# Kernel tuning notes

Hardware: AMD Instinct MI355X
Metric: run time of the kernel (lower is better)

The kernel has to match this reference:

```python
"""Hybrid bidirectional encoder trunk (DEPTH post-norm layers) applied to two request groups with shared weights.

Each layer: adaLN-modulated input -> one combined input projection whose columns are split into
(a) differential-attention heads (rotary, two softmax maps per head, learned lambda, headwise RMSNorm)
and (b) Fourier channel groups (real part of orthonormal 2-D DFT over (positions, group channels),
then a per-group linear map); outputs concatenated -> one output projection -> gated DeepNorm
post-LayerNorm residual; then an adaLN-modulated dense SwiGLU FFN with the same residual rule.

Inputs: x_prompt (BATCH, SEQ, D_MODEL), x_sample (DEC_BATCH, DEC_SEQ, D_MODEL),
        c_prompt (BATCH, D_MODEL), c_sample (DEC_BATCH, D_MODEL), weights stacked over DEPTH.
Outputs: (y_prompt (BATCH, SEQ, D_MODEL), y_sample (DEC_BATCH, DEC_SEQ, D_MODEL)).
"""
import math
import jax, jax.numpy as jnp
from jax import lax

D_MODEL = 1024
BATCH = 16
SEQ = 2048
DEPTH = 1
DEC_BATCH = 2
DEC_SEQ = 16384

N_ATTN_HEADS = 4
QK_DIM = 64
V_DIM = 2 * QK_DIM
ATTN_WIDTH = N_ATTN_HEADS * V_DIM
QK_WIDTH = N_ATTN_HEADS * 2 * QK_DIM
N_FOURIER_GROUPS = 4
FOURIER_GROUP_DIM = 128
FOURIER_WIDTH = N_FOURIER_GROUPS * FOURIER_GROUP_DIM
MIX_WIDTH = ATTN_WIDTH + FOURIER_WIDTH
IN_WIDTH = 2 * QK_WIDTH + ATTN_WIDTH + FOURIER_WIDTH
D_FF = -(-8 * D_MODEL // (3 * 256)) * 256
ROPE_THETA = 10000.0
Q_BLOCK = 128
LN_EPS = 1e-5
ALPHA = (2 * DEPTH) ** 0.25
BETA = (8 * DEPTH) ** -0.25
N_MOD = 6


def _layer_norm(x):
    xf = x.astype(jnp.float32)
    mu = xf.mean(-1, keepdims=True)
    var = jnp.square(xf - mu).mean(-1, keepdims=True)
    return ((xf - mu) * lax.rsqrt(var + LN_EPS)).astype(x.dtype)


def _rms_norm(x):
    xf = x.astype(jnp.float32)
    return (xf * lax.rsqrt(jnp.mean(xf * xf, -1, keepdims=True) + LN_EPS)).astype(x.dtype)


def _rope_tables(seq):
    inv = ROPE_THETA ** (-jnp.arange(0, QK_DIM, 2, dtype=jnp.float32) / QK_DIM)
    ang = jnp.arange(seq, dtype=jnp.float32)[:, None] * inv[None, :]
    return jnp.cos(ang), jnp.sin(ang)


def _apply_rope(x, cos, sin):
    c = cos[None, :, None, None, :]
    s = sin[None, :, None, None, :]
    x1, x2 = jnp.split(x.astype(jnp.float32), 2, axis=-1)
    return jnp.concatenate([x1 * c - x2 * s, x2 * c + x1 * s], axis=-1).astype(x.dtype)


def _diff_attention(q, k, v, lam):
    b, s = q.shape[0], q.shape[1]
    nb = s // Q_BLOCK
    scale = QK_DIM ** -0.5
    qb = q.reshape(b, nb, Q_BLOCK, N_ATTN_HEADS, 2, QK_DIM).transpose(1, 0, 2, 3, 4, 5)

    def block(qi):
        sc = jnp.einsum('bqhcd,bkhcd->bhcqk', qi, k, preferred_element_type=jnp.float32) * scale
        p = jax.nn.softmax(sc, axis=-1)
        w = p[:, :, 0] - lam * p[:, :, 1]
        return jnp.einsum('bhqk,bkhd->bqhd', w.astype(v.dtype), v)

    o = lax.map(block, qb)
    return o.transpose(1, 0, 2, 3, 4).reshape(b, s, N_ATTN_HEADS, V_DIM)


def _fourier_mix(u, w_f):
    b, s, _ = u.shape
    ug = u.reshape(b, s, N_FOURIER_GROUPS, FOURIER_GROUP_DIM).astype(jnp.float32)
    f = jnp.fft.fft2(ug, axes=(1, 3), norm='ortho').real.astype(u.dtype)
    return jnp.einsum('bsgc,gcd->bsgd', f, w_f).reshape(b, s, FOURIER_WIDTH)


def _layer(x, c, l, w_ada, b_ada, w_in, lambda_q1, lambda_k1, lambda_q2, lambda_k2, subln_g,
           w_fourier, w_out, ln1_g, ln1_b, w_gate, w_up, w_down, ln2_g, ln2_b):
    b, s, _ = x.shape
    lambda_init = 0.8 - 0.6 * math.exp(-0.3 * l)
    mod = jnp.einsum('bd,de->be', jax.nn.silu(c), w_ada[l]) + b_ada[l]
    sh1, sc1, g1, sh2, sc2, g2 = jnp.split(mod[:, None, :], N_MOD, axis=-1)

    h = _layer_norm(x) * (1 + sc1) + sh1
    proj = jnp.einsum('bsd,de->bse', h, w_in[l])
    q, k, v, u = jnp.split(proj, [QK_WIDTH, 2 * QK_WIDTH, 2 * QK_WIDTH + ATTN_WIDTH], axis=-1)
    cos, sin = _rope_tables(s)
    q = _apply_rope(q.reshape(b, s, N_ATTN_HEADS, 2, QK_DIM), cos, sin)
    k = _apply_rope(k.reshape(b, s, N_ATTN_HEADS, 2, QK_DIM), cos, sin)
    v = v.reshape(b, s, N_ATTN_HEADS, V_DIM)
    lam = (jnp.exp(jnp.sum(lambda_q1[l].astype(jnp.float32) * lambda_k1[l].astype(jnp.float32)))
           - jnp.exp(jnp.sum(lambda_q2[l].astype(jnp.float32) * lambda_k2[l].astype(jnp.float32)))
           + lambda_init)
    o = _diff_attention(q, k, v, lam)
    o = _rms_norm(o) * subln_g[l] * (1 - lambda_init)
    f = _fourier_mix(u, w_fourier[l])
    mixed = jnp.concatenate([o.reshape(b, s, ATTN_WIDTH), f], axis=-1)
    mix_out = jnp.einsum('bse,ed->bsd', mixed, w_out[l])
    x = _layer_norm(ALPHA * x + (1 + g1) * mix_out) * ln1_g[l] + ln1_b[l]

    h = _layer_norm(x) * (1 + sc2) + sh2
    a = jax.nn.silu(jnp.einsum('bsd,df->bsf', h, w_gate[l])) * jnp.einsum('bsd,df->bsf', h, w_up[l])
    ffn = jnp.einsum('bsf,fd->bsd', a, w_down[l])
    x = _layer_norm(ALPHA * x + (1 + g2) * ffn) * ln2_g[l] + ln2_b[l]
    return x


def setup_inputs(seed: int = 0) -> dict:
    key = jax.random.key(seed)
    ks = jax.random.split(key, 24)
    nrm = lambda k, shape, s: jax.random.normal(k, shape, jnp.float32) * s
    w_in = nrm(ks[4], (DEPTH, D_MODEL, IN_WIDTH), D_MODEL ** -0.5)
    v_scale = jnp.concatenate([jnp.ones((2 * QK_WIDTH,), jnp.float32),
                               jnp.full((ATTN_WIDTH,), BETA, jnp.float32),
                               jnp.ones((FOURIER_WIDTH,), jnp.float32)])
    w_in = w_in * v_scale
    return {
        'x_prompt': nrm(ks[0], (BATCH, SEQ, D_MODEL), 1.0),
        'x_sample': nrm(ks[1], (DEC_BATCH, DEC_SEQ, D_MODEL), 1.0),
        'c_prompt': nrm(ks[2], (BATCH, D_MODEL), 1.0),
        'c_sample': nrm(ks[3], (DEC_BATCH, D_MODEL), 1.0),
        'w_ada': nrm(ks[5], (DEPTH, D_MODEL, N_MOD * D_MODEL), 0.1 * D_MODEL ** -0.5),
        'b_ada': nrm(ks[6], (DEPTH, N_MOD * D_MODEL), 0.01),
        'w_in': w_in,
        'lambda_q1': nrm(ks[7], (DEPTH, QK_DIM), 0.1),
        'lambda_k1': nrm(ks[8], (DEPTH, QK_DIM), 0.1),
        'lambda_q2': nrm(ks[9], (DEPTH, QK_DIM), 0.1),
        'lambda_k2': nrm(ks[10], (DEPTH, QK_DIM), 0.1),
        'subln_g': 1.0 + nrm(ks[11], (DEPTH, V_DIM), 0.02),
        'w_fourier': nrm(ks[12], (DEPTH, N_FOURIER_GROUPS, FOURIER_GROUP_DIM, FOURIER_GROUP_DIM), FOURIER_GROUP_DIM ** -0.5),
        'w_out': nrm(ks[13], (DEPTH, MIX_WIDTH, D_MODEL), BETA * MIX_WIDTH ** -0.5),
        'ln1_g': 1.0 + nrm(ks[14], (DEPTH, D_MODEL), 0.02),
        'ln1_b': nrm(ks[15], (DEPTH, D_MODEL), 0.02),
        'w_gate': nrm(ks[16], (DEPTH, D_MODEL, D_FF), BETA * D_MODEL ** -0.5),
        'w_up': nrm(ks[17], (DEPTH, D_MODEL, D_FF), BETA * D_MODEL ** -0.5),
        'w_down': nrm(ks[18], (DEPTH, D_FF, D_MODEL), BETA * D_FF ** -0.5),
        'ln2_g': 1.0 + nrm(ks[19], (DEPTH, D_MODEL), 0.02),
        'ln2_b': nrm(ks[20], (DEPTH, D_MODEL), 0.02),
    }


def reference(x_prompt, x_sample, c_prompt, c_sample, w_ada, b_ada, w_in, lambda_q1, lambda_k1,
              lambda_q2, lambda_k2, subln_g, w_fourier, w_out, ln1_g, ln1_b, w_gate, w_up, w_down,
              ln2_g, ln2_b):
    y_prompt = x_prompt
    y_sample = x_sample
    for l in range(DEPTH):
        y_prompt = _layer(y_prompt, c_prompt, l, w_ada, b_ada, w_in, lambda_q1, lambda_k1, lambda_q2,
                          lambda_k2, subln_g, w_fourier, w_out, ln1_g, ln1_b, w_gate, w_up, w_down,
                          ln2_g, ln2_b)
        y_sample = _layer(y_sample, c_sample, l, w_ada, b_ada, w_in, lambda_q1, lambda_k1, lambda_q2,
                          lambda_k2, subln_g, w_fourier, w_out, ln1_g, ln1_b, w_gate, w_up, w_down,
                          ln2_g, ln2_b)
    return (y_prompt, y_sample)
```

## Files before the change

kernel.hip:

```cpp
#include <hip/hip_runtime.h>
#include <hip/hip_cooperative_groups.h>
#include <cstdio>
#include <cstdint>
#include <cmath>
namespace cg = cooperative_groups;

constexpr int DM = 1024, NTOK = 65536, TOKP = 32768, SEQ_P = 2048, SEQ_S = 16384, NBATCH = 18, DFF = 2816, NMOD = 6 * DM;
constexpr float LN_EPS = 1e-5f;
constexpr float ALPHA_C = 1.189207115002721f;
constexpr float LAMBDA_INIT = 0.2f;
constexpr size_t MiB = 1u << 20;
constexpr size_t WS_WIN = 0, WS_WOUT = 4 * MiB, WS_WGU = 6 * MiB, WS_WDN = 17 * MiB, WS_WFD = 23 * MiB, WS_MOD = 24 * MiB, WS_DFT = 25 * MiB, WS_ROPE = 26 * MiB;
constexpr size_t WS_STAT = 30 * MiB;
constexpr size_t WS_H1 = 32 * MiB, WS_X = 160 * MiB;
constexpr size_t WS_Y1 = 32 * MiB;
constexpr size_t WS_Q = 288 * MiB;
constexpr size_t WS_YP = 544 * MiB;
constexpr size_t WS_A = 288 * MiB;
constexpr size_t WS_MIX = 672 * MiB;
constexpr size_t WS_END = 800 * MiB;
constexpr size_t WS_BAR = 800 * MiB;
constexpr int LDS_BYTES = 139264;

typedef unsigned short bf16_t;
#define LAS __attribute__((address_space(3)))
__device__ __forceinline__ int opaque_tid() { int t = threadIdx.x; asm volatile("" : "+v"(t)); return t; }
namespace pg8 {
#define PG8_LAS __attribute__((address_space(3)))
typedef unsigned short bf16_t;
typedef short bf16x8 __attribute__((ext_vector_type(8)));
typedef float f32x4 __attribute__((ext_vector_type(4)));
typedef unsigned u32x4 __attribute__((ext_vector_type(4)));
constexpr int BM = 256, BK = 64, HALF = 128, HTB = HALF * BK * 2  , STAGE_BYTES = 8 * HTB, NXCD = 8, WGM = 8;

__host__ __device__ __forceinline__ int lds_byte(int r, int c) { const int st = (r >> 4) * 2 + (c >> 5), rr = r & 15, cc = c & 31, ob = rr * 64 + cc * 2; return st * 1024 + (ob ^ (((ob >> 9) & 1) << 5)); }
__host__ __device__ __forceinline__ void stage_rc(int b, int& R, int& C) { const int st = b / 1024, sb = b % 1024, swz = sb ^ (((sb >> 9) & 1) << 5); R = (st >> 1) * 16 + swz / 64; C = (st & 1) * 32 + (swz % 64) / 2; }
__host__ __device__ __forceinline__ int perm32(int rho) { const int n = rho >> 4, i = rho & 15; return 8 * (i >> 2) + 4 * n + (i & 3); }

struct Unit { int pm, pn; };
struct Gemm { const bf16_t* A; const bf16_t* Bt; int M, N, K; int ld = 0; int kwin = 0; };

struct StaticOrder {
    int nM, nN, nwg, G, c;
    __host__ __device__ void init(int M, int N, int G_, int c_) { nM = M / BM; nN = N / BM; nwg = nM * nN; G = G_; c = c_; }
    __host__ __device__ bool next(int i, Unit& u) const {
        const long L = (long)i * G + c; if (L >= nwg) return false;
        int wgid = (int)L; { const int q = nwg / NXCD, r = nwg % NXCD, xcd = wgid % NXCD, off = wgid / NXCD; wgid = (xcd < r ? xcd * (q + 1) : r * (q + 1) + (xcd - r) * q) + off; }
        const int nig = WGM * nN, gid = wgid / nig, fm = gid * WGM, gsz = (nM - fm) < WGM ? (nM - fm) : WGM;
        u.pm = fm + ((wgid % nig) % gsz); u.pn = (wgid % nig) / gsz; return true;
    }
    __device__ __forceinline__ void a_ready(const Unit&) const {}
    __device__ __forceinline__ void done(const Unit&) const {}
};

__device__ __forceinline__ unsigned cvt_pk_bf16(float lo, float hi) { unsigned r; asm volatile("v_cvt_pk_bf16_f32 %0, %1, %2" : "=v"(r) : "v"(lo), "v"(hi)); return r; }
typedef float f32x2 __attribute__((ext_vector_type(2)));
typedef unsigned u32x2 __attribute__((ext_vector_type(2)));
struct EpiPlain {
    static constexpr bool PERM = true, AFTER_DRAIN = false;
    bf16_t* O; int ldc; int coff;
    __device__ __forceinline__ void operator()(const f32x4 (&acc)[2][2][4][2], const Unit& u, int wr, int wc, int fr, int fq) const {
        const int row0 = u.pm * BM + wr * 64 + fr; const int col0 = coff + u.pn * BM + wc * 32 + 8 * fq;
#pragma unroll
        for (int ai = 0; ai < 2; ++ai)
#pragma unroll
            for (int m = 0; m < 4; ++m) { bf16_t* rowp = O + (size_t)(row0 + ai * HALF + m * 16) * ldc + col0;
#pragma unroll
                for (int bj = 0; bj < 2; ++bj) { const f32x4 v0 = acc[ai][bj][m][0], v1 = acc[ai][bj][m][1];
                    u32x4 w; w.x = cvt_pk_bf16(v0[0], v0[1]); w.y = cvt_pk_bf16(v0[2], v0[3]); w.z = cvt_pk_bf16(v1[0], v1[1]); w.w = cvt_pk_bf16(v1[2], v1[3]);
                    *(u32x4*)(rowp + bj * HALF) = w; } }
    }
};
struct EpiInProj {
    static constexpr bool PERM = true, AFTER_DRAIN = false;
    bf16_t* qkvu; const float* rope;
    __device__ __forceinline__ void operator()(const f32x4 (&acc)[2][2][4][2], const Unit& u, int wr, int wc, int fr, int fq) const {
        const int row0 = u.pm * BM + wr * 64 + fr; const int region = u.pn >> 1; const int colt = (u.pn & 1) * BM + wc * 32 + 8 * fq;
        bf16_t* base = qkvu + (size_t)region * ((size_t)65536 * 512);
#pragma unroll
        for (int ai = 0; ai < 2; ++ai)
#pragma unroll
            for (int m = 0; m < 4; ++m) { const int row = row0 + ai * HALF + m * 16; const int s = row < 32768 ? (row & 2047) : (row & 16383);
                bf16_t* rowp = base + (size_t)row * 512;
#pragma unroll
                for (int bj = 0; bj < 2; ++bj) { const int col0 = colt + bj * HALF; const f32x4 v0 = acc[ai][bj][m][0], v1 = acc[ai][bj][m][1];
                    if (region < 2) {
                        const int g64 = col0 >> 6, j = (col0 & 63) >> 3;
                        const f32x4 cs = *(const f32x4*)(rope + (size_t)s * 64 + 4 * j), sn = *(const f32x4*)(rope + (size_t)s * 64 + 32 + 4 * j);
                        const float qs = (region == 0) ? 0.18033688011112042f : 1.0f;
                        const f32x4 o1 = (v0 * cs - v1 * sn) * qs, o2 = (v1 * cs + v0 * sn) * qs;
                        u32x2 w1, w2; w1.x = cvt_pk_bf16(o1[0], o1[1]); w1.y = cvt_pk_bf16(o1[2], o1[3]); w2.x = cvt_pk_bf16(o2[0], o2[1]); w2.y = cvt_pk_bf16(o2[2], o2[3]);
                        *(u32x2*)(rowp + g64 * 64 + 4 * j) = w1; *(u32x2*)(rowp + g64 * 64 + 32 + 4 * j) = w2;
                    } else {
                        u32x4 w; w.x = cvt_pk_bf16(v0[0], v0[1]); w.y = cvt_pk_bf16(v0[2], v0[3]); w.z = cvt_pk_bf16(v1[0], v1[1]); w.w = cvt_pk_bf16(v1[2], v1[3]);
                        *(u32x4*)(rowp + col0) = w; }
                } }
    }
};
struct EpiGateUp {
    static constexpr bool PERM = true, AFTER_DRAIN = false;
    bf16_t* A;
    __device__ __forceinline__ void operator()(const f32x4 (&acc)[2][2][4][2], const Unit& u, int wr, int wc, int fr, int fq) const {
        const int row0 = u.pm * BM + wr * 64 + fr; const int p0 = u.pn * BM + wc * 32 + 8 * fq;
#pragma unroll
        for (int ai = 0; ai < 2; ++ai)
#pragma unroll
            for (int m = 0; m < 4; ++m) { bf16_t* rowp = A + (size_t)(row0 + ai * HALF + m * 16) * 2816;
#pragma unroll
                for (int bj = 0; bj < 2; ++bj) { const f32x4 g = acc[ai][bj][m][0], up = acc[ai][bj][m][1]; f32x4 o;
#pragma unroll
                    for (int e = 0; e < 4; ++e) { const float sg = __builtin_amdgcn_rcpf(1.0f + __builtin_amdgcn_exp2f(-1.4426950408889634f * g[e])); o[e] = g[e] * sg * up[e]; }
                    u32x2 w; w.x = cvt_pk_bf16(o[0], o[1]); w.y = cvt_pk_bf16(o[2], o[3]);
                    *(u32x2*)(rowp + ((p0 + bj * HALF) >> 1)) = w; } }
    }
};
struct EpiResid {
    static constexpr bool PERM = true, AFTER_DRAIN = false;
    const float* xa; const float* xb; float* out; const float* gate;
    __device__ __forceinline__ void operator()(const f32x4 (&acc)[2][2][4][2], const Unit& u, int wr, int wc, int fr, int fq) const {
        const int row0 = u.pm * BM + wr * 64 + fr; const int col0 = u.pn * BM + wc * 32 + 8 * fq;
        const int rb = u.pm * BM; const int bi = rb < 32768 ? (rb >> 11) : 16 + ((rb - 32768) >> 14);
        f32x4 gv[2][2];
#pragma unroll
        for (int bj = 0; bj < 2; ++bj)
#pragma unroll
            for (int n = 0; n < 2; ++n) gv[bj][n] = *(const f32x4*)(gate + (size_t)bi * 6144 + col0 + bj * HALF + 4 * n) + 1.0f;
#pragma unroll
        for (int ai = 0; ai < 2; ++ai)
#pragma unroll
            for (int m = 0; m < 4; ++m) { const int row = row0 + ai * HALF + m * 16;
                const float* xr = (row < 32768 ? xa + (size_t)row * 1024 : xb + (size_t)(row - 32768) * 1024) + col0; float* orow = out + (size_t)row * 1024 + col0;
#pragma unroll
                for (int bj = 0; bj < 2; ++bj)
#pragma unroll
                    for (int n = 0; n < 2; ++n) { const f32x4 xv = *(const f32x4*)(xr + bj * HALF + 4 * n);
                        *(f32x4*)(orow + bj * HALF + 4 * n) = xv * 1.189207115002721f + gv[bj][n] * acc[ai][bj][m][n]; } }
    }
};
struct EpiResidBf {
    static constexpr bool PERM = true, AFTER_DRAIN = false;
    const float* xa; const float* xb; bf16_t* out; const float* gate;
    __device__ __forceinline__ void operator()(const f32x4 (&acc)[2][2][4][2], const Unit& u, int wr, int wc, int fr, int fq) const {
        const int row0 = u.pm * BM + wr * 64 + fr; const int col0 = u.pn * BM + wc * 32 + 8 * fq;
        const int rb = u.pm * BM; const int bi = rb < 32768 ? (rb >> 11) : 16 + ((rb - 32768) >> 14);
        f32x4 gv[2][2];
#pragma unroll
        for (int bj = 0; bj < 2; ++bj)
#pragma unroll
            for (int n = 0; n < 2; ++n) gv[bj][n] = *(const f32x4*)(gate + (size_t)bi * 6144 + col0 + bj * HALF + 4 * n) + 1.0f;
#pragma unroll
        for (int ai = 0; ai < 2; ++ai)
#pragma unroll
            for (int m = 0; m < 4; ++m) { const int row = row0 + ai * HALF + m * 16;
                const float* xr = (row < 32768 ? xa + (size_t)row * 1024 : xb + (size_t)(row - 32768) * 1024) + col0; bf16_t* orow = out + (size_t)row * 1024 + col0;
#pragma unroll
                for (int bj = 0; bj < 2; ++bj) { const f32x4 x0 = *(const f32x4*)(xr + bj * HALF), x1 = *(const f32x4*)(xr + bj * HALF + 4);
                    const f32x4 v0 = x0 * 1.189207115002721f + gv[bj][0] * acc[ai][bj][m][0], v1 = x1 * 1.189207115002721f + gv[bj][1] * acc[ai][bj][m][1];
                    u32x4 w; w.x = cvt_pk_bf16(v0[0], v0[1]); w.y = cvt_pk_bf16(v0[2], v0[3]); w.z = cvt_pk_bf16(v1[0], v1[1]); w.w = cvt_pk_bf16(v1[2], v1[3]);
                    *(u32x4*)(orow + bj * HALF) = w; } }
    }
};
struct EpiResidLn {
    static constexpr bool PERM = true, AFTER_DRAIN = false;
    const bf16_t* y1; const float* stats; const float* lg; const float* lb; bf16_t* out; const float* gate;
    __device__ __forceinline__ void operator()(const f32x4 (&acc)[2][2][4][2], const Unit& u, int wr, int wc, int fr, int fq) const {
        const int row0 = u.pm * BM + wr * 64 + fr; const int col0 = u.pn * BM + wc * 32 + 8 * fq;
        const int rb = u.pm * BM; const int bi = rb < 32768 ? (rb >> 11) : 16 + ((rb - 32768) >> 14);
        f32x4 gv[2][2], lgv[2][2], lbv[2][2];
#pragma unroll
        for (int bj = 0; bj < 2; ++bj)
#pragma unroll
            for (int n = 0; n < 2; ++n) { gv[bj][n] = *(const f32x4*)(gate + (size_t)bi * 6144 + col0 + bj * HALF + 4 * n) + 1.0f;
                lgv[bj][n] = *(const f32x4*)(lg + col0 + bj * HALF + 4 * n) * 1.189207115002721f; lbv[bj][n] = *(const f32x4*)(lb + col0 + bj * HALF + 4 * n) * 1.189207115002721f; }
#pragma unroll
        for (int ai = 0; ai < 2; ++ai)
// ... 507 lines not shown
    }
    const int gt = bid * 512 + tid, NGT = G * 512;
    for (int i = gt; i < SEQ_S * 32; i += NGT) { const int s = i >> 5, k = i & 31; const float ang = (float)s * P.inv_freq[k]; float sn, cs; sincos_acc(ang, sn, cs);
        float* rp = (float*)(ws + WS_ROPE) + (size_t)s * 64; rp[k] = cs; rp[32 + k] = sn; }
    for (int i = gt; i < 128 * 128; i += NGT) { const int k = i >> 7, n = i & 127; const float fr = (float)((k * n) & 127) * (1.0f / 128.0f);
        const float c = __builtin_amdgcn_cosf(fr), s = __builtin_amdgcn_sinf(fr); bf16_t* t = (bf16_t*)(ws + WS_DFT);
        t[i] = (bf16_t)f2bf(c); t[16384 + i] = (bf16_t)f2bf(s); t[32768 + i] = (bf16_t)f2bf(-s); }
    for (int i = gt; i < 512 * 1024; i += NGT) { const int n = i >> 10, k = i & 1023, g = n >> 7, c = n & 127, g2 = k >> 8, ri = (k >> 7) & 1, c1 = k & 127; float v = 0.f;
        if (g == g2) { const float* wf = P.in[I_WF] + (size_t)g * 16384 + c; float a = 0.f;
            for (int j = 0; j < 128; ++j) { const float fr = (float)((c1 * j) & 127) * (1.0f / 128.0f); const float t = ri ? __builtin_amdgcn_sinf(fr) : __builtin_amdgcn_cosf(fr); a += t * wf[j * 128]; }
            v = a * 0.08838834764831845f; }
        ((bf16_t*)(ws + WS_WFD))[i] = (bf16_t)f2bf(v); }
}

__device__ __forceinline__ void ln_stats(f32x4 (&v)[4], float& mean, float& rstd) {
    float s = 0.f;
#pragma unroll
    for (int j = 0; j < 4; ++j) s += (v[j].x + v[j].y) + (v[j].z + v[j].w);
    mean = wave_sum(s) * (1.f / DM); float s2 = 0.f;
#pragma unroll
    for (int j = 0; j < 4; ++j) { v[j] = v[j] - mean; s2 += (v[j].x * v[j].x + v[j].y * v[j].y) + (v[j].z * v[j].z + v[j].w * v[j].w); }
    rstd = 1.f / sqrtf(wave_sum(s2) * (1.f / DM) + LN_EPS);
}
constexpr int RW = 4;
__device__ __forceinline__ void p1_lnmod(const Params& P) {
    const int lane = threadIdx.x & 63, gw = blockIdx.x * 8 + (threadIdx.x >> 6), NGW = gridDim.x * 8;
    const float* mod = (const float*)(P.ws + WS_MOD); bf16_t* H = (bf16_t*)(P.ws + WS_H1);
    for (int rb = gw * RW; rb < NTOK; rb += NGW * RW) {
        const float* mb = mod + (size_t)batch_of_row(rb) * NMOD;
        f32x4 v[RW][4]; float rstd[RW];
#pragma unroll
        for (int q = 0; q < RW; ++q) { const int row = rb + q; const float* xr = row < TOKP ? P.in[I_XP] + (size_t)row * DM : P.in[I_XS] + (size_t)(row - TOKP) * DM;
#pragma unroll
            for (int j = 0; j < 4; ++j) v[q][j] = ((const f32x4*)xr)[lane + 64 * j]; }
        f32x4 sh[4], sc[4];
#pragma unroll
        for (int j = 0; j < 4; ++j) { sh[j] = ((const f32x4*)mb)[lane + 64 * j]; sc[j] = ((const f32x4*)(mb + 1024))[lane + 64 * j] + 1.0f; }
#pragma unroll
        for (int q = 0; q < RW; ++q) { float mean; ln_stats(v[q], mean, rstd[q]); }
#pragma unroll
        for (int q = 0; q < RW; ++q) { unsigned long long* o8 = (unsigned long long*)(H + (size_t)(rb + q) * DM) + lane;
#pragma unroll
            for (int j = 0; j < 4; ++j) { const f32x4 h = v[q][j] * rstd[q] * sc[j] + sh[j];
                o8[64 * j] = (unsigned long long)pk2(h.x, h.y) | ((unsigned long long)pk2(h.z, h.w) << 32); } }
    }
}
__device__ __forceinline__ void p5_ln1(const Params& P) {
    const int lane = threadIdx.x & 63, gw = blockIdx.x * 8 + (threadIdx.x >> 6), NGW = gridDim.x * 8;
    const float* mod = (const float*)(P.ws + WS_MOD); bf16_t* H = (bf16_t*)(P.ws + WS_MIX); const bf16_t* Y = (const bf16_t*)(P.ws + WS_Y1);
    for (int rb = gw * RW; rb < NTOK; rb += NGW * RW) {
        const float* mb = mod + (size_t)batch_of_row(rb) * NMOD;
        f32x4 v[RW][4]; float rstd[RW];
#pragma unroll
        for (int q = 0; q < RW; ++q) { const bf16_t* yr = Y + (size_t)(rb + q) * DM;
#pragma unroll
            for (int j = 0; j < 4; ++j) { const u32x2 yw = ((const u32x2*)yr)[lane + 64 * j];
                v[q][j] = (f32x4){__builtin_bit_cast(float, yw.x << 16), __builtin_bit_cast(float, yw.x & 0xffff0000u), __builtin_bit_cast(float, yw.y << 16), __builtin_bit_cast(float, yw.y & 0xffff0000u)}; } }
#pragma unroll
        for (int q = 0; q < RW; ++q) { float mean; ln_stats(v[q], mean, rstd[q]); if (lane == 0) { float* st = (float*)(P.ws + WS_STAT) + 2 * (size_t)(rb + q); st[0] = mean; st[1] = rstd[q]; } }
#pragma unroll
        for (int j = 0; j < 4; ++j) { const f32x4 g = ((const f32x4*)P.in[I_LN1G])[lane + 64 * j], b = ((const f32x4*)P.in[I_LN1B])[lane + 64 * j];
#pragma unroll
            for (int q = 0; q < RW; ++q) v[q][j] = v[q][j] * rstd[q] * g + b; }
#pragma unroll
        for (int q = 0; q < RW; ++q) { float mean; ln_stats(v[q], mean, rstd[q]); }
#pragma unroll
        for (int j = 0; j < 4; ++j) { const f32x4 sh = ((const f32x4*)(mb + 3072))[lane + 64 * j], sc = ((const f32x4*)(mb + 4096))[lane + 64 * j] + 1.0f;
#pragma unroll
            for (int q = 0; q < RW; ++q) { const f32x4 h = v[q][j] * rstd[q] * sc + sh;
                ((unsigned long long*)(H + (size_t)(rb + q) * DM))[lane + 64 * j] = (unsigned long long)pk2(h.x, h.y) | ((unsigned long long)pk2(h.z, h.w) << 32); } }
    }
}
__device__ __forceinline__ void p8_ln2(const Params& P) {
    const int lane = threadIdx.x & 63, gw = blockIdx.x * 8 + (threadIdx.x >> 6), NGW = gridDim.x * 8;
    for (int rb = gw * RW; rb < NTOK; rb += NGW * RW) {
        f32x4 v[RW][4]; float rstd[RW];
#pragma unroll
        for (int q = 0; q < RW; ++q) { const bf16_t* zr = (const bf16_t*)(P.ws + WS_X) + (size_t)(rb + q) * DM;
#pragma unroll
            for (int j = 0; j < 4; ++j) { const u32x2 zw = ((const u32x2*)zr)[lane + 64 * j];
                v[q][j] = (f32x4){__builtin_bit_cast(float, zw.x << 16), __builtin_bit_cast(float, zw.x & 0xffff0000u), __builtin_bit_cast(float, zw.y << 16), __builtin_bit_cast(float, zw.y & 0xffff0000u)}; } }
#pragma unroll
        for (int q = 0; q < RW; ++q) { float mean; ln_stats(v[q], mean, rstd[q]); }
#pragma unroll
        for (int j = 0; j < 4; ++j) { const f32x4 g = ((const f32x4*)P.in[I_LN2G])[lane + 64 * j], b = ((const f32x4*)P.in[I_LN2B])[lane + 64 * j];
#pragma unroll
            for (int q = 0; q < RW; ++q) ((f32x4*)(P.out + (size_t)(rb + q) * DM))[lane + 64 * j] = v[q][j] * rstd[q] * g + b; }
    }
}

constexpr int FPB = 576;
typedef short v4i16_t __attribute__((ext_vector_type(4)));
__device__ __forceinline__ bf16x8 fft_bfrag(const LAS unsigned char* p) {
    const s16x4 lo = __builtin_bit_cast(s16x4, __builtin_amdgcn_ds_read_tr16_b64_v4i16((LAS v4i16_t*)p));
    const s16x4 hi = __builtin_bit_cast(s16x4, __builtin_amdgcn_ds_read_tr16_b64_v4i16((LAS v4i16_t*)(p + 4 * FPB)));
    return (bf16x8){lo[0], lo[1], lo[2], lo[3], hi[0], hi[1], hi[2], hi[3]};
}
__device__ __forceinline__ int crow16(int r, int hi) { return (r & 3) + 8 * (r >> 2) + 4 * hi; }

__device__ __forceinline__ void fa_sample_tile(const Params& P, unsigned char* lds, int tile) {
    const int tid = threadIdx.x, lane = tid & 63, wid = tid >> 6, r32 = lane & 31, hi = lane >> 5;
    const int g = tile & 3, n2p = (tile >> 2) & 63, b = tile >> 8;
    const bf16_t* U = (const bf16_t*)(P.ws + WS_Q) + (size_t)3 * NTOK * 512; bf16_t* YP = (bf16_t*)(P.ws + WS_YP);
    const size_t tok0 = (size_t)TOKP + (size_t)b * SEQ_S;
#pragma unroll
    for (int i = 0; i < 8; ++i) { const int c = tid + 512 * i, n1 = c >> 5, w = c & 31, t2 = w >> 4, c8 = w & 15;
        const u32x4 v = *(const u32x4*)(U + (tok0 + 128 * n1 + 2 * n2p + t2) * 512 + g * 128 + c8 * 8);
        *(u32x4*)(lds + n1 * FPB + (t2 * 128 + c8 * 8) * 2) = v; }
    __syncthreads();
    const int wm = wid & 3, wn = wid >> 2;
    const bf16_t* Wc = (const bf16_t*)(P.ws + WS_DFT); const bf16_t* Wn = Wc + 32768;
    const LAS unsigned char* lb = (const LAS unsigned char*)lds + (8 * hi + ((lane & 15) >> 2)) * FPB + (16 * ((lane >> 4) & 1) + 4 * (lane & 3)) * 2 + wn * 256;
    const int n2 = 2 * n2p + wn;
#pragma unroll 1
    for (int half = 0; half < 2; ++half) {
        f32x16 ar[2] = {}, ai[2] = {};
#pragma unroll 4
        for (int kk = 0; kk < 8; ++kk) {
            const bf16x8 fc = *(const bf16x8*)(Wc + (wm * 32 + r32) * 128 + kk * 16 + 8 * hi), fn = *(const bf16x8*)(Wn + (wm * 32 + r32) * 128 + kk * 16 + 8 * hi);
#pragma unroll
            for (int nb = 0; nb < 2; ++nb) { const bf16x8 bf = fft_bfrag(lb + kk * 16 * FPB + (half * 2 + nb) * 64);
                ar[nb] = __builtin_amdgcn_mfma_f32_32x32x16_bf16(fc, bf, ar[nb], 0, 0, 0); ai[nb] = __builtin_amdgcn_mfma_f32_32x32x16_bf16(fn, bf, ai[nb], 0, 0, 0); }
        }
#pragma unroll
        for (int r = 0; r < 16; ++r) { const int k1 = wm * 32 + crow16(r, hi); const float fr = (float)(k1 * n2) * (1.0f / 16384.0f);
            const float tc = __builtin_amdgcn_cosf(fr) * (1.0f / 128.0f), ts = __builtin_amdgcn_sinf(fr) * (1.0f / 128.0f);
            bf16_t* yrow = YP + (tok0 + (size_t)k1 * 128 + n2) * 1024 + g * 256 + half * 64 + r32;
#pragma unroll
            for (int nb = 0; nb < 2; ++nb) { const float yr = ar[nb][r], yi = ai[nb][r];
                yrow[nb * 32] = (bf16_t)f2bf(yr * tc + yi * ts); yrow[128 + nb * 32] = (bf16_t)f2bf(yi * tc - yr * ts); } }
    }
    __syncthreads();
}
__device__ const float C16T[16] = {1.f, 0.9238795325112867f, 0.7071067811865476f, 0.3826834323650898f, 0.f, -0.3826834323650898f, -0.7071067811865476f, -0.9238795325112867f,
                                   -1.f, -0.9238795325112867f, -0.7071067811865476f, -0.3826834323650898f, 0.f, 0.3826834323650898f, 0.7071067811865476f, 0.9238795325112867f};
__device__ __forceinline__ void fa_prompt(const Params& P) {
    const bf16_t* U = (const bf16_t*)(P.ws + WS_Q) + (size_t)3 * NTOK * 512; bf16_t* YP = (bf16_t*)(P.ws + WS_YP);
    const int NGT = gridDim.x * 512;
    for (int it = blockIdx.x * 512 + threadIdx.x; it < 16 * 128 * 256; it += NGT) {
        const int cp = it & 255, n2 = (it >> 8) & 127, b = it >> 15; float x0[16], x1[16];
#pragma unroll
        for (int n1 = 0; n1 < 16; ++n1) { const unsigned w = *(const unsigned*)(U + ((size_t)b * SEQ_P + 128 * n1 + n2) * 512 + 2 * cp); x0[n1] = __builtin_bit_cast(float, w << 16); x1[n1] = __builtin_bit_cast(float, w & 0xffff0000u); }
        const int col = 2 * cp, g = col >> 7, ch = col & 127;
#pragma unroll
        for (int k1 = 0; k1 < 16; ++k1) { float r0 = 0.f, i0 = 0.f, r1 = 0.f, i1 = 0.f;
#pragma unroll
            for (int n1 = 0; n1 < 16; ++n1) { const float c = C16T[(k1 * n1) & 15], s = C16T[((k1 * n1) + 12) & 15]; r0 += x0[n1] * c; i0 -= x0[n1] * s; r1 += x1[n1] * c; i1 -= x1[n1] * s; }
            const float fr = (float)(k1 * n2) * (1.0f / 2048.0f); const float sc = 0.022097086912079608f;
            const float tc = __builtin_amdgcn_cosf(fr) * sc, ts = __builtin_amdgcn_sinf(fr) * sc;
            bf16_t* yrow = YP + ((size_t)b * SEQ_P + (size_t)k1 * 128 + n2) * 1024 + g * 256 + ch;
            *(unsigned*)yrow = pk2(r0 * tc + i0 * ts, r1 * tc + i1 * ts); *(unsigned*)(yrow + 128) = pk2(i0 * tc - r0 * ts, i1 * tc - r1 * ts); }
    }
}
__device__ __forceinline__ void fc_tile(const Params& P, unsigned char* lds, size_t tokb, int N1, int k1, int g) {
    const int tid = threadIdx.x, lane = tid & 63, wid = tid >> 6, r32 = lane & 31, hi = lane >> 5;
    const bf16_t* YP = (const bf16_t*)(P.ws + WS_YP); bf16_t* X = (bf16_t*)(P.ws + WS_X);
#pragma unroll
    for (int i = 0; i < 8; ++i) { const int c = tid + 512 * i, n2 = c >> 5, w = c & 31;
        const u32x4 v = *(const u32x4*)(YP + (tokb + (size_t)k1 * 128 + n2) * 1024 + g * 256 + w * 8);
        *(u32x4*)(lds + n2 * FPB + w * 16) = v; }
    __syncthreads();
    const int wm = wid & 3, wn = wid >> 2;
    const bf16_t* Wc = (const bf16_t*)(P.ws + WS_DFT); const bf16_t* Ws = Wc + 16384; const bf16_t* Wn = Wc + 32768;
    const LAS unsigned char* lb = (const LAS unsigned char*)lds + (8 * hi + ((lane & 15) >> 2)) * FPB + (16 * ((lane >> 4) & 1) + 4 * (lane & 3)) * 2 + wn * 128;
    f32x16 ar[2] = {}, ai[2] = {};
#pragma unroll 4
    for (int kk = 0; kk < 8; ++kk) { const int ao = (wm * 32 + r32) * 128 + kk * 16 + 8 * hi;
        const bf16x8 fc = *(const bf16x8*)(Wc + ao), fs = *(const bf16x8*)(Ws + ao), fn = *(const bf16x8*)(Wn + ao);
#pragma unroll
        for (int nb = 0; nb < 2; ++nb) { const bf16x8 bre = fft_bfrag(lb + kk * 16 * FPB + nb * 64), bim = fft_bfrag(lb + kk * 16 * FPB + 256 + nb * 64);
            ar[nb] = __builtin_amdgcn_mfma_f32_32x32x16_bf16(fc, bre, ar[nb], 0, 0, 0); ar[nb] = __builtin_amdgcn_mfma_f32_32x32x16_bf16(fs, bim, ar[nb], 0, 0, 0);
            ai[nb] = __builtin_amdgcn_mfma_f32_32x32x16_bf16(fc, bim, ai[nb], 0, 0, 0); ai[nb] = __builtin_amdgcn_mfma_f32_32x32x16_bf16(fn, bre, ai[nb], 0, 0, 0); }
    }
#pragma unroll
    for (int r = 0; r < 16; ++r) { const int k2 = wm * 32 + crow16(r, hi);
        bf16_t* xrow = X + (tokb + (size_t)k1 + (size_t)N1 * k2) * 1024 + g * 256 + wn * 64 + r32;
#pragma unroll
        for (int nb = 0; nb < 2; ++nb) { xrow[nb * 32] = (bf16_t)f2bf(ar[nb][r]); xrow[128 + nb * 32] = (bf16_t)f2bf(ai[nb][r]); } }
    __syncthreads();
}

#define XB_TMO      128
#define XB_XCNT(j)  (256  + 64 * (j))
#define XB_XSUB(j)  (1280 + 64 * (j))
#define XB_XGEN(j)  (2304 + 64 * (j))
#define XB_TOP      3328
#define XB_TOPGEN   3392
#define XCD_BAR_WORDS 3456
#define XB_SPIN_CAP (1u << 18)

__device__ __forceinline__ unsigned xb_ld(unsigned* p)              { return __hip_atomic_load(p, __ATOMIC_RELAXED, __HIP_MEMORY_SCOPE_AGENT); }
__device__ __forceinline__ unsigned xb_add(unsigned* p, unsigned v) { return __hip_atomic_fetch_add(p, v, __ATOMIC_RELAXED, __HIP_MEMORY_SCOPE_AGENT); }
__device__ __forceinline__ unsigned xb_xcc_id() { return (unsigned)__builtin_amdgcn_s_getreg((3 << 11) | 20) & 0xFu; }
#define XB_SPIN(cond, bar) do { unsigned _sp = 0; while (cond) { __builtin_amdgcn_s_sleep(1); \
    if ((++_sp & 255u) == 0u) { if (xb_ld(&(bar)[XB_TMO])) break; if (_sp > XB_SPIN_CAP) { atomicAdd(&(bar)[XB_TMO], 1u); break; } } } } while (0)

struct XcdBarrier {
    unsigned* bar; unsigned x;
    volatile LAS unsigned* st;
};

__device__ __forceinline__ XcdBarrier xcd_barrier_post(unsigned* bar, volatile LAS unsigned* st) {
    XcdBarrier b; b.bar = bar; b.x = xb_xcc_id(); b.st = st;
    if (threadIdx.x == 0) (void)xb_add(&bar[XB_XCNT(b.x)], 1u);
    return b;
}
__device__ __forceinline__ void xcd_barrier_complete(unsigned* bar, unsigned x, unsigned& nloc, unsigned& nx) {
    const unsigned G = gridDim.x * gridDim.y * gridDim.z;
    unsigned sum, cnt, mine, sp = 0u;
    for (;;) {
        sum = 0u; cnt = 0u; mine = 0u;
#pragma unroll
        for (unsigned j = 0; j < 16; ++j) { const unsigned c = xb_ld(&bar[XB_XCNT(j)]); sum += c; cnt += (c > 0u) ? 1u : 0u; mine = (j == x) ? c : mine; }
        if (sum == G) break;
        __builtin_amdgcn_s_sleep(1);
        if ((++sp & 255u) == 0u) { if (xb_ld(&bar[XB_TMO])) break; if (sp > XB_SPIN_CAP) { atomicAdd(&bar[XB_TMO], 1u); break; } }
    }
    nloc = mine > 0u ? mine : 1u; nx = cnt > 0u ? cnt : 1u;
}

__device__ __forceinline__ void xcd_barrier(const XcdBarrier& b) {
    asm volatile("s_waitcnt vmcnt(0)" ::: "memory");
    __syncthreads();
    if (threadIdx.x == 0) {
        unsigned* bar = b.bar;
        __builtin_amdgcn_s_waitcnt(0);
        unsigned nloc = b.st[0], nx = b.st[1];
        if (nloc == 0u) { xcd_barrier_complete(bar, b.x, nloc, nx); b.st[0] = nloc; b.st[1] = nx; }
        const unsigned old = xb_add(&bar[XB_XSUB(b.x)], 1u);
        const unsigned gen = old / nloc;
        if (old + 1u == (gen + 1u) * nloc) {
            __builtin_amdgcn_fence(__ATOMIC_RELEASE, "agent");
            asm volatile("s_waitcnt vmcnt(0)" ::: "memory");
            const unsigned og = xb_add(&bar[XB_TOP], 1u);
            const unsigned tg = og / nx;
            if (og + 1u == (tg + 1u) * nx) xb_add(&bar[XB_TOPGEN], 1u);
            else XB_SPIN(xb_ld(&bar[XB_TOPGEN]) == tg, bar);
            __builtin_amdgcn_fence(__ATOMIC_ACQUIRE, "agent");
            xb_add(&bar[XB_XGEN(b.x)], 1u);
            asm volatile("s_waitcnt vmcnt(0)" ::: "memory");
        } else {
            XB_SPIN(xb_ld(&bar[XB_XGEN(b.x)]) == gen, bar);
            __builtin_amdgcn_fence(__ATOMIC_ACQUIRE, "agent");
            asm volatile("s_waitcnt vmcnt(0)" ::: "memory");
        }
    }
    __syncthreads();
}

__device__ __forceinline__ void grid_bar(unsigned* ctr, unsigned target) {
    asm volatile("s_waitcnt vmcnt(0) lgkmcnt(0)" ::: "memory");
    __syncthreads();
    if (threadIdx.x == 0) {
        __builtin_amdgcn_fence(__ATOMIC_RELEASE, "agent");
        asm volatile("s_waitcnt vmcnt(0)" ::: "memory");
        __hip_atomic_fetch_add(ctr, 1u, __ATOMIC_RELAXED, __HIP_MEMORY_SCOPE_AGENT);
        while (__hip_atomic_load(ctr, __ATOMIC_RELAXED, __HIP_MEMORY_SCOPE_AGENT) < target) __builtin_amdgcn_s_sleep(2);
        __builtin_amdgcn_fence(__ATOMIC_ACQUIRE, "agent");
        asm volatile("s_waitcnt vmcnt(0)" ::: "memory");
    }
    __syncthreads();
}

__global__ void __launch_bounds__(512, 2) fwd_megakernel(Params P) {
    extern __shared__ __attribute__((aligned(16))) unsigned char lds[];
    cg::grid_group grid = cg::this_grid();
    unsigned char* ws = P.ws; const int G = gridDim.x, bid = blockIdx.x;
    bf16_t* Qb = (bf16_t*)(ws + WS_Q); const size_t QS = (size_t)NTOK * 512;
    const float* mod = (const float*)(ws + WS_MOD);
    volatile LAS unsigned* xst = (volatile LAS unsigned*)((LAS unsigned char*)lds + (LDS_BYTES - 64));
    if (threadIdx.x < 2) xst[threadIdx.x] = 0u;
    __syncthreads();
    const XcdBarrier xbar = xcd_barrier_post((unsigned*)(ws + WS_BAR), xst);
#define GBAR() xcd_barrier(xbar)

    p0_prologue(P, lds);
    grid.sync();
    p1_lnmod(P);
    GBAR();
#ifndef NO_PH_P2
    { pg8::Gemm g{(const bf16_t*)(ws + WS_H1), (const bf16_t*)(ws + WS_WIN), NTOK, 2048, 1024}; pg8::StaticOrder S; S.init(NTOK, 2048, G, bid);
      pg8::EpiInProj E{Qb, (const float*)(ws + WS_ROPE)};
      pg8::gemm_phase<pg8::EpiInProj, pg8::StaticOrder, true, true>((LAS unsigned char*)lds, g, S, E); }
#endif
    GBAR();
#ifndef NO_PH_FA
    for (int t = bid; t < 512; t += G) fa_sample_tile(P, lds, t);
    fa_prompt(P);
#endif
    GBAR();
#ifndef NO_PH_FC
    for (int t = bid; t < 2048; t += G) {
        if (t < 1024) { const int g = t & 3, k1 = (t >> 2) & 127, b = t >> 9; fc_tile(P, lds, (size_t)TOKP + (size_t)b * SEQ_S, 128, k1, g); }
        else { const int t2 = t - 1024, g = t2 & 3, k1 = (t2 >> 2) & 15, b = t2 >> 6; fc_tile(P, lds, (size_t)b * SEQ_P, 16, k1, g); }
    }
#endif
    GBAR();
#ifndef NO_PH_FD
    { pg8::Gemm g{(const bf16_t*)(ws + WS_X), (const bf16_t*)(ws + WS_WFD), NTOK, 512, 512, 1024, 1};     pg8::StaticOrder S; S.init(NTOK, 512, G, bid);
      pg8::EpiPlain E{(bf16_t*)(ws + WS_MIX), 1024, 512};
      pg8::gemm_phase<pg8::EpiPlain, pg8::StaticOrder, true, true>((LAS unsigned char*)lds, g, S, E); }
    __syncthreads();
#endif
#ifndef NO_PH_ATT
    {
        float lam;
        { float s1 = 0.f, s2 = 0.f;
          for (int i = 0; i < 64; ++i) { s1 += P.in[I_LQ1][i] * P.in[I_LK1][i]; s2 += P.in[I_LQ2][i] * P.in[I_LK2][i]; }
          lam = expf(s1) - expf(s2) + LAMBDA_INIT; }
        for (int idx = bid; idx < 2048; idx += G) {
            int b, h, qb, seq; size_t tok0;
            if (idx < 1024) { const int bh = idx & 7; qb = idx >> 3; b = bh >> 2; h = bh & 3; seq = SEQ_S; tok0 = (size_t)TOKP + (size_t)b * SEQ_S; }
            else { const int i2 = idx - 1024, x = i2 & 7, y = i2 >> 3; qb = y & 15; const int bh = x + 8 * (y >> 4); b = bh >> 2; h = bh & 3; seq = SEQ_P; tok0 = (size_t)b * SEQ_P; }
            const bf16_t* Qp = Qb + (tok0 + (size_t)qb * 128) * 512 + h * 128; const bf16_t* Kp = Qb + QS + tok0 * 512 + h * 128; const bf16_t* Vp = Qb + 2 * QS + tok0 * 512 + h * 128;
            bf16_t* Op = (bf16_t*)(ws + WS_MIX) + (tok0 + (size_t)qb * 128) * 1024 + h * 128;
            if (!att::attn_unit<true>(Qp, Kp, Vp, Op, seq, (char*)lds, lam, P.in[I_SUBG]))
                (void)att::attn_unit<false>(Qp, Kp, Vp, Op, seq, (char*)lds, lam, P.in[I_SUBG]);
        }
    }
#endif
    GBAR();
#ifndef NO_PH_P4
    { pg8::Gemm g{(const bf16_t*)(ws + WS_MIX), (const bf16_t*)(ws + WS_WOUT), NTOK, 1024, 1024}; pg8::StaticOrder S; S.init(NTOK, 1024, G, bid);
      pg8::EpiResidBf E{P.in[I_XP], P.in[I_XS], (bf16_t*)(ws + WS_Y1), mod + 2048};
      pg8::gemm_phase<pg8::EpiResidBf, pg8::StaticOrder, true, true>((LAS unsigned char*)lds, g, S, E); }
#endif
    GBAR();
#ifndef NO_PH_P5
    p5_ln1(P);
#endif
    GBAR();
#ifndef NO_PH_P6
    { pg8::Gemm g{(const bf16_t*)(ws + WS_MIX), (const bf16_t*)(ws + WS_WGU), NTOK, 5632, 1024}; pg8::StaticOrder S; S.init(NTOK, 5632, G, bid);
      pg8::EpiGateUp E{(bf16_t*)(ws + WS_A)};
      pg8::gemm_phase<pg8::EpiGateUp, pg8::StaticOrder, true, true>((LAS unsigned char*)lds, g, S, E); }
#endif
    GBAR();
#ifndef NO_PH_P7
    { pg8::Gemm g{(const bf16_t*)(ws + WS_A), (const bf16_t*)(ws + WS_WDN), NTOK, 1024, 2816}; pg8::StaticOrder S; S.init(NTOK, 1024, G, bid);
      pg8::EpiResidLn E{(const bf16_t*)(ws + WS_Y1), (const float*)(ws + WS_STAT), P.in[I_LN1G], P.in[I_LN1B], (bf16_t*)(ws + WS_X), mod + 5120};
      pg8::gemm_phase<pg8::EpiResidLn, pg8::StaticOrder, true, true>((LAS unsigned char*)lds, g, S, E); }
#endif
    GBAR();
#ifndef NO_PH_P8
    p8_ln2(P);
#endif
}

extern "C" void kernel_launch(void* const* d_in, const int* in_sizes, int n_in, void* d_out, int out_size, void* d_ws, size_t ws_size, hipStream_t stream) {
    static int grid = 0;
    if (grid == 0) {
        if (n_in != 21 || out_size != NTOK * DM || ws_size < WS_END + 16384) { fprintf(stderr, "kernel_launch: unexpected shapes (n_in %d out %d ws %zu)\n", n_in, out_size, ws_size); grid = -1; return; }
        int dev = 0, cus = 0, per_cu = 0;
        (void)hipGetDevice(&dev); (void)hipDeviceGetAttribute(&cus, hipDeviceAttributeMultiprocessorCount, dev);
        if (hipFuncSetAttribute((const void*)fwd_megakernel, hipFuncAttributeMaxDynamicSharedMemorySize, LDS_BYTES) != hipSuccess) { fprintf(stderr, "kernel_launch: hipFuncSetAttribute failed\n"); grid = -1; return; }
        if (hipOccupancyMaxActiveBlocksPerMultiprocessor(&per_cu, (const void*)fwd_megakernel, 512, LDS_BYTES) != hipSuccess || per_cu < 1) { fprintf(stderr, "kernel_launch: occupancy query gave %d\n", per_cu); per_cu = 1; }
        (void)hipGetLastError();
        grid = cus * 1;
        if (grid <= 0) grid = 256;
    }
    if (grid < 0) return;
    Params p{};
    for (int i = 0; i < 21; ++i) p.in[i] = (const float*)d_in[i];
    p.out = (float*)d_out; p.ws = (unsigned char*)d_ws;
    for (int i = 0; i < 32; ++i) p.inv_freq[i] = (float)pow(10000.0, -(double)i / 32.0);
    (void)hipMemsetAsync((unsigned char*)d_ws + WS_BAR, 0, 16384, stream);
    void* args[] = {&p};
    hipError_t e = hipLaunchCooperativeKernel((const void*)fwd_megakernel, dim3(grid), dim3(512), args, LDS_BYTES, stream);
    if (e != hipSuccess) fprintf(stderr, "kernel_launch: cooperative launch failed: %s (grid %d)\n", hipGetErrorString(e), grid);
}
```

Baseline: 3.927 ms.

## Fuse Fourier per-group linear map into the DFT tile and drop the FD GEMM phase

The per-group Fourier linear map (the FD GEMM) now runs inside each FFT column tile. Each tile stages the DFT result in LDS, multiplies it by that group's 128x256 weight slice (staged in LDS once per group change), and writes straight into the mix buffer. This removes the X intermediate write and read, one grid barrier, and a separate GEMM phase. The cost is a larger LDS allocation, which may lower occupancy, plus an extra small MFMA loop and more syncthreads per tile.

```diff
diff --git a/kernel.hip b/kernel.hip
--- a/kernel.hip
+++ b/kernel.hip
@@ -20,7 +20,7 @@
 constexpr size_t WS_MIX = 672 * MiB;
 constexpr size_t WS_END = 800 * MiB;
 constexpr size_t WS_BAR = 800 * MiB;
-constexpr int LDS_BYTES = 139264;
+constexpr int LDS_BYTES = 147456;
 
 typedef unsigned short bf16_t;
 #define LAS __attribute__((address_space(3)))
@@ -834,9 +834,16 @@
             *(unsigned*)yrow = pk2(r0 * tc + i0 * ts, r1 * tc + i1 * ts); *(unsigned*)(yrow + 128) = pk2(i0 * tc - r0 * ts, i1 * tc - r1 * ts); }
     }
 }
+constexpr int XP = 528, FC_WG_OFF = 73728;
+__device__ __forceinline__ void fc_stage_wg(const Params& P, unsigned char* lds, int g) {
+    const bf16_t* W = (const bf16_t*)(P.ws + WS_WFD) + (size_t)(g * 128) * 1024 + g * 256;
+#pragma unroll
+    for (int i = 0; i < 8; ++i) { const int c = threadIdx.x + 512 * i, n = c >> 5, w = c & 31;
+        *(u32x4*)(lds + FC_WG_OFF + n * XP + w * 16) = *(const u32x4*)(W + (size_t)n * 1024 + w * 8); }
+}
 __device__ __forceinline__ void fc_tile(const Params& P, unsigned char* lds, size_t tokb, int N1, int k1, int g) {
     const int tid = threadIdx.x, lane = tid & 63, wid = tid >> 6, r32 = lane & 31, hi = lane >> 5;
-    const bf16_t* YP = (const bf16_t*)(P.ws + WS_YP); bf16_t* X = (bf16_t*)(P.ws + WS_X);
+    const bf16_t* YP = (const bf16_t*)(P.ws + WS_YP);
 #pragma unroll
     for (int i = 0; i < 8; ++i) { const int c = tid + 512 * i, n2 = c >> 5, w = c & 31;
         const u32x4 v = *(const u32x4*)(YP + (tokb + (size_t)k1 * 128 + n2) * 1024 + g * 256 + w * 8);
@@ -854,11 +861,26 @@
             ar[nb] = __builtin_amdgcn_mfma_f32_32x32x16_bf16(fc, bre, ar[nb], 0, 0, 0); ar[nb] = __builtin_amdgcn_mfma_f32_32x32x16_bf16(fs, bim, ar[nb], 0, 0, 0);
             ai[nb] = __builtin_amdgcn_mfma_f32_32x32x16_bf16(fc, bim, ai[nb], 0, 0, 0); ai[nb] = __builtin_amdgcn_mfma_f32_32x32x16_bf16(fn, bre, ai[nb], 0, 0, 0); }
     }
+    __syncthreads();
+#pragma unroll
+    for (int r = 0; r < 16; ++r) { const int k2 = wm * 32 + crow16(r, hi); bf16_t* xr = (bf16_t*)(lds + k2 * XP) + wn * 64 + r32;
+#pragma unroll
+        for (int nb = 0; nb < 2; ++nb) { xr[nb * 32] = (bf16_t)f2bf(ar[nb][r]); xr[128 + nb * 32] = (bf16_t)f2bf(ai[nb][r]); } }
+    __syncthreads();
+    const unsigned char* wgl = lds + FC_WG_OFF + (wn * 64 + r32) * XP + 16 * hi;
+    const unsigned char* xa = lds + (wm * 32 + r32) * XP + 16 * hi;
+    f32x16 oc[2] = {};
+#pragma unroll 4
+    for (int kk = 0; kk < 16; ++kk) { const bf16x8 af = *(const bf16x8*)(xa + kk * 32);
+#pragma unroll
+        for (int nb = 0; nb < 2; ++nb) { const bf16x8 bfr = *(const bf16x8*)(wgl + nb * 32 * XP + kk * 32);
+            oc[nb] = __builtin_amdgcn_mfma_f32_32x32x16_bf16(af, bfr, oc[nb], 0, 0, 0); } }
+    bf16_t* MX = (bf16_t*)(P.ws + WS_MIX);
 #pragma unroll
     for (int r = 0; r < 16; ++r) { const int k2 = wm * 32 + crow16(r, hi);
-        bf16_t* xrow = X + (tokb + (size_t)k1 + (size_t)N1 * k2) * 1024 + g * 256 + wn * 64 + r32;
-#pragma unroll
-        for (int nb = 0; nb < 2; ++nb) { xrow[nb * 32] = (bf16_t)f2bf(ar[nb][r]); xrow[128 + nb * 32] = (bf16_t)f2bf(ai[nb][r]); } }
+        bf16_t* orow = MX + (tokb + (size_t)k1 + (size_t)N1 * k2) * 1024 + 512 + g * 128 + wn * 64 + r32;
+#pragma unroll
+        for (int nb = 0; nb < 2; ++nb) orow[nb * 32] = (bf16_t)f2bf(oc[nb][r]); }
     __syncthreads();
 }
 
@@ -972,18 +994,15 @@
 #endif
     GBAR();
 #ifndef NO_PH_FC
-    for (int t = bid; t < 2048; t += G) {
-        if (t < 1024) { const int g = t & 3, k1 = (t >> 2) & 127, b = t >> 9; fc_tile(P, lds, (size_t)TOKP + (size_t)b * SEQ_S, 128, k1, g); }
-        else { const int t2 = t - 1024, g = t2 & 3, k1 = (t2 >> 2) & 15, b = t2 >> 6; fc_tile(P, lds, (size_t)b * SEQ_P, 16, k1, g); }
-    }
+    { int g_staged = -1;
+      for (int t = bid; t < 2048; t += G) {
+        const int g = t & 3;
+        if (g != g_staged) { __syncthreads(); fc_stage_wg(P, lds, g); g_staged = g; }
+        if (t < 1024) { const int k1 = (t >> 2) & 127, b = t >> 9; fc_tile(P, lds, (size_t)TOKP + (size_t)b * SEQ_S, 128, k1, g); }
+        else { const int t2 = t - 1024, k1 = (t2 >> 2) & 15, b = t2 >> 6; fc_tile(P, lds, (size_t)b * SEQ_P, 16, k1, g); }
+      } }
 #endif
-    GBAR();
-#ifndef NO_PH_FD
-    { pg8::Gemm g{(const bf16_t*)(ws + WS_X), (const bf16_t*)(ws + WS_WFD), NTOK, 512, 512, 1024, 1};     pg8::StaticOrder S; S.init(NTOK, 512, G, bid);
-      pg8::EpiPlain E{(bf16_t*)(ws + WS_MIX), 1024, 512};
-      pg8::gemm_phase<pg8::EpiPlain, pg8::StaticOrder, true, true>((LAS unsigned char*)lds, g, S, E); }
-    __syncthreads();
-#endif
+    __syncthreads();
 #ifndef NO_PH_ATT
     {
         float lam;
```

After: 3.909 ms. No clear change (-0.5%).
